# Optimization experiments

Hardware: AMD Instinct MI355X
Metric: run time of the kernel (lower is better)

The kernel has to match this reference:

```python
import jax, jax.numpy as jnp
from jax import lax

D_MODEL = 1024
BATCH = 32
SEQ = 2048
DEPTH = 2
DEC_BATCH = 16
DEC_SEQ = 2048

GRID_W = 64
ROPE_THETA = 10000.0
EPS = 1e-6
NEG = -1e30
Q_BLOCK = 128
HEAD_DIM = 64
N_BRANCH = 4
BRANCH_W = 256
A_HEADS = 4
A_NOPE = 64
A_ROPE = 32
A_V = 64
A_Q_LORA = 256
A_KV_LORA = 128
A_IN = A_Q_LORA + A_KV_LORA + A_ROPE
B_HEADS = 4
B_KV = 2
B_IN = (B_HEADS + 2 * B_KV) * HEAD_DIM
C_HEADS = 4
C_KV = 2
C_WINDOW = 128
C_BLOCK = 128
C_IN = (C_HEADS + 2 * C_KV) * HEAD_DIM
D_HEADS = 4
D_KV = 2
D_GROUPS = ((128, 1), (512, 4), (2048, 16))
D_BLOCK = 64
D_GROUP_IN = (D_HEADS + 2 * D_KV) * HEAD_DIM
D_IN = len(D_GROUPS) * D_GROUP_IN
GATE_IN = N_BRANCH * BRANCH_W
MERGE_IN = N_BRANCH * D_MODEL
N_IN = A_IN + B_IN + C_IN + D_IN + GATE_IN + MERGE_IN


def _split_cols(a, sizes):
    idx, acc = [], 0
    for s in sizes[:-1]:
        acc += s
        idx.append(acc)
    return jnp.split(a, idx, axis=-1)


def _rms_norm(x, g):
    xf = x.astype(jnp.float32)
    y = xf * lax.rsqrt(jnp.mean(xf * xf, axis=-1, keepdims=True) + EPS)
    return (y * g.astype(jnp.float32)).astype(x.dtype)


def _rope(x, pos):
    d = x.shape[-1]
    half = d // 2
    freqs = ROPE_THETA ** (-jnp.arange(half, dtype=jnp.float32) * 2.0 / d)
    ang = pos.astype(jnp.float32)[:, None] * freqs[None, :]
    ang = ang.reshape((ang.shape[0],) + (1,) * (x.ndim - 3) + (half,))
    cos, sin = jnp.cos(ang), jnp.sin(ang)
    xf = x.astype(jnp.float32)
    x1, x2 = xf[..., :half], xf[..., half:]
    return jnp.concatenate([x1 * cos - x2 * sin, x1 * sin + x2 * cos], axis=-1).astype(x.dtype)


def _axial_rope(x, rows, cols):
    half = x.shape[-1] // 2
    return jnp.concatenate([_rope(x[..., :half], rows), _rope(x[..., half:], cols)], axis=-1)


def _dense_attention(q, k, v, scale):
    bn, t = q.shape[:2]
    nb = t // Q_BLOCK
    qb = jnp.moveaxis(q.reshape((bn, nb, Q_BLOCK) + q.shape[2:]), 1, 0)

    def one(qblk):
        s = jnp.einsum('bqhgd,bkhd->bhgqk', qblk, k, preferred_element_type=jnp.float32) * scale
        p = jax.nn.softmax(s, axis=-1)
        return jnp.einsum('bhgqk,bkhd->bqhgd', p.astype(v.dtype), v)

    o = lax.map(one, qb)
    return jnp.moveaxis(o, 0, 1).reshape((bn, t) + o.shape[3:])


def _banded_attention(q, k, v, window, block, scale):
    bn, length = q.shape[:2]
    nb = -(-length // block)
    lp = nb * block
    qp = jnp.pad(q, ((0, 0), (0, lp - length)) + ((0, 0),) * (q.ndim - 2))
    kpad = ((0, 0), (block, lp - length + block), (0, 0), (0, 0))
    kb = jnp.pad(k, kpad).reshape((bn, nb + 2, block) + k.shape[2:])
    vb = jnp.pad(v, kpad).reshape((bn, nb + 2, block) + v.shape[2:])
    kw = jnp.concatenate([kb[:, :-2], kb[:, 1:-1], kb[:, 2:]], axis=2)
    vw = jnp.concatenate([vb[:, :-2], vb[:, 1:-1], vb[:, 2:]], axis=2)
    qb = qp.reshape((bn, nb, block) + q.shape[2:])

    def one(args):
        qblk, kblk, vblk, i = args
        qpos = i * block + jnp.arange(block)
        kpos = (i - 1) * block + jnp.arange(3 * block)
        valid = (jnp.abs(qpos[:, None] - kpos[None, :]) <= window) & (kpos[None, :] >= 0) & (kpos[None, :] < length)
        s = jnp.einsum('bqhgd,bkhd->bhgqk', qblk, kblk, preferred_element_type=jnp.float32) * scale
        s = jnp.where(valid, s, NEG)
        lse = jax.nn.logsumexp(s, axis=-1)
        p = jnp.exp(s - lse[..., None])
        o = jnp.einsum('bhgqk,bkhd->bqhgd', p.astype(vblk.dtype), vblk)
        return o, jnp.moveaxis(lse, 3, 1)

    o, lse = lax.map(one, (jnp.moveaxis(qb, 1, 0), jnp.moveaxis(kw, 1, 0), jnp.moveaxis(vw, 1, 0), jnp.arange(nb)))
    o = jnp.moveaxis(o, 0, 1).reshape((bn, lp) + o.shape[3:])[:, :length]
    lse = jnp.moveaxis(lse, 0, 1).reshape((bn, lp) + lse.shape[3:])[:, :length]
    return o, lse


def _mla_mixer(h, pos, q_a_norm, w_q_up, kv_a_norm, w_kv_up):
    bn, t = h.shape[:2]
    q_lat, kv_lat, k_rope = _split_cols(h, [A_Q_LORA, A_KV_LORA, A_ROPE])
    q = (_rms_norm(q_lat, q_a_norm) @ w_q_up).reshape(bn, t, A_HEADS, A_NOPE + A_ROPE)
    kv = (_rms_norm(kv_lat, kv_a_norm) @ w_kv_up).reshape(bn, t, A_HEADS, A_NOPE + A_V)
    q = jnp.concatenate([q[..., :A_NOPE], _rope(q[..., A_NOPE:], pos)], axis=-1)
    k_r = _rope(k_rope[:, :, None, :], pos)
    k = jnp.concatenate([kv[..., :A_NOPE], jnp.broadcast_to(k_r, (bn, t, A_HEADS, A_ROPE))], axis=-1)
    v = kv[..., A_NOPE:]
    o = _dense_attention(q[:, :, :, None, :], k, v, (A_NOPE + A_ROPE) ** -0.5)
    return o.reshape(bn, t, A_HEADS * A_V)


def _axial_gqa_mixer(h, rows, cols, q_norm, k_norm):
    bn, t = h.shape[:2]
    q, k, v = _split_cols(h, [B_HEADS * HEAD_DIM, B_KV * HEAD_DIM, B_KV * HEAD_DIM])
    q = _axial_rope(_rms_norm(q.reshape(bn, t, B_HEADS, HEAD_DIM), q_norm), rows, cols)
    k = _axial_rope(_rms_norm(k.reshape(bn, t, B_KV, HEAD_DIM), k_norm), rows, cols)
    q = q.reshape(bn, t, B_KV, B_HEADS // B_KV, HEAD_DIM)
    v = v.reshape(bn, t, B_KV, HEAD_DIM)
    o = _dense_attention(q, k, v, HEAD_DIM ** -0.5)
    return o.reshape(bn, t, B_HEADS * HEAD_DIM)


def _sink_window_mixer(h, pos, sink):
    bn, t = h.shape[:2]
    g = C_HEADS // C_KV
    q, k, v = _split_cols(h, [C_HEADS * HEAD_DIM, C_KV * HEAD_DIM, C_KV * HEAD_DIM])
    q = _rope(q.reshape(bn, t, C_HEADS, HEAD_DIM), pos).reshape(bn, t, C_KV, g, HEAD_DIM)
    k = _rope(k.reshape(bn, t, C_KV, HEAD_DIM), pos)
    v = v.reshape(bn, t, C_KV, HEAD_DIM)
    o, lse = _banded_attention(q, k, v, C_WINDOW, C_BLOCK, HEAD_DIM ** -0.5)
    lse_tot = jnp.logaddexp(lse, sink.astype(jnp.float32).reshape(C_KV, g))
    o = o * jnp.exp(lse - lse_tot)[..., None].astype(o.dtype)
    return o.reshape(bn, t, C_HEADS * HEAD_DIM)


def _dilated_mixer(h, pos):
    bn, t = h.shape[:2]
    g = D_HEADS // D_KV
    outs, lses = [], []
    for gi, (window, dil) in enumerate(D_GROUPS):
        hg = h[..., gi * D_GROUP_IN:(gi + 1) * D_GROUP_IN]
        q, k, v = _split_cols(hg, [D_HEADS * HEAD_DIM, D_KV * HEAD_DIM, D_KV * HEAD_DIM])
        q = _rope(q.reshape(bn, t, D_HEADS, HEAD_DIM), pos).reshape(bn, t, D_KV, g, HEAD_DIM)
        k = _rope(k.reshape(bn, t, D_KV, HEAD_DIM), pos)
        v = v.reshape(bn, t, D_KV, HEAD_DIM)

        def to_strided(a, dil=dil):
            rest = a.shape[2:]
            a = a.reshape((bn, t // dil, dil) + rest)
            return jnp.moveaxis(a, 2, 1).reshape((bn * dil, t // dil) + rest)

        def from_strided(a, dil=dil):
            rest = a.shape[2:]
            a = a.reshape((bn, dil, t // dil) + rest)
            return jnp.moveaxis(a, 1, 2).reshape((bn, t) + rest)

        o, lse = _banded_attention(to_strided(q), to_strided(k), to_strided(v), window // (2 * dil), D_BLOCK, HEAD_DIM ** -0.5)
        outs.append(from_strided(o))
        lses.append(from_strided(lse))
    w = jax.nn.softmax(jnp.stack(lses, axis=0), axis=0)
    o = jnp.einsum('nbthg,nbthgd->bthgd', w.astype(outs[0].dtype), jnp.stack(outs, axis=0))
    return o.reshape(bn, t, D_HEADS * HEAD_DIM)


def _layer(x, pos, rows, cols, norm_g, w_in, a_q_norm, w_q_up, a_kv_norm, w_kv_up,
           b_q_norm, b_k_norm, c_sink, w_branch, w_out):
    bn, t = x.shape[:2]
    xn = _rms_norm(x, norm_g)
    h = xn @ w_in
    h_a, h_b, h_c, h_d, z, mg = _split_cols(h, [A_IN, B_IN, C_IN, D_IN, GATE_IN, MERGE_IN])
    ys = [
        _mla_mixer(h_a, pos, a_q_norm, w_q_up, a_kv_norm, w_kv_up),
        _axial_gqa_mixer(h_b, rows, cols, b_q_norm, b_k_norm),
        _sink_window_mixer(h_c, pos, c_sink),
        _dilated_mixer(h_d, pos),
    ]
    merged = jnp.zeros_like(x)
    for i in range(N_BRANCH):
        yi = ys[i] * jax.nn.silu(z[..., i * BRANCH_W:(i + 1) * BRANCH_W])
        gi = jax.nn.sigmoid(mg[..., i * D_MODEL:(i + 1) * D_MODEL])
        merged = merged + gi * (yi @ w_branch[i])
    return x + merged @ w_out


def _trunk(x, norm_in, w_in, a_q_norm, w_q_up, a_kv_norm, w_kv_up,
           b_q_norm, b_k_norm, c_sink, w_branch, w_out, final_norm):
    t = x.shape[1]
    rows_n = t // GRID_W
    pos = jnp.arange(t)
    rows = jnp.repeat(jnp.arange(rows_n), GRID_W)
    cols = jnp.tile(jnp.arange(GRID_W), rows_n)
    for l in range(DEPTH):
        x = _layer(x, pos, rows, cols, norm_in[l], w_in[l], a_q_norm[l], w_q_up[l], a_kv_norm[l], w_kv_up[l],
                   b_q_norm[l], b_k_norm[l], c_sink[l], w_branch[l], w_out[l])
    return _rms_norm(x, final_norm)


def setup_inputs(seed: int = 0) -> dict:
    key = jax.random.key(seed)
    ks = jax.random.split(key, 16)
    f = jnp.float32

    def gain(k, shape):
        return jnp.ones(shape, f) + 0.02 * jax.random.normal(k, shape, f)

    return {
        'x_prompt': jax.random.normal(ks[0], (BATCH, SEQ, D_MODEL), f),
        'x_sample': jax.random.normal(ks[1], (DEC_BATCH, DEC_SEQ, D_MODEL), f),
        'norm_in': gain(ks[2], (DEPTH, D_MODEL)),
        'w_in': jax.random.normal(ks[3], (DEPTH, D_MODEL, N_IN), f) * D_MODEL ** -0.5,
        'a_q_norm': gain(ks[4], (DEPTH, A_Q_LORA)),
        'w_q_up': jax.random.normal(ks[5], (DEPTH, A_Q_LORA, A_HEADS * (A_NOPE + A_ROPE)), f) * A_Q_LORA ** -0.5,
        'a_kv_norm': gain(ks[6], (DEPTH, A_KV_LORA)),
        'w_kv_up': jax.random.normal(ks[7], (DEPTH, A_KV_LORA, A_HEADS * (A_NOPE + A_V)), f) * A_KV_LORA ** -0.5,
        'b_q_norm': gain(ks[8], (DEPTH, HEAD_DIM)),
        'b_k_norm': gain(ks[9], (DEPTH, HEAD_DIM)),
        'c_sink': 0.5 * jax.random.normal(ks[10], (DEPTH, C_HEADS), f),
        'w_branch': jax.random.normal(ks[11], (DEPTH, N_BRANCH, BRANCH_W, D_MODEL), f) * BRANCH_W ** -0.5,
        'w_out': jax.random.normal(ks[12], (DEPTH, D_MODEL, D_MODEL), f) * D_MODEL ** -0.5,
        'final_norm': gain(ks[13], (D_MODEL,)),
    }


def reference(x_prompt, x_sample, norm_in, w_in, a_q_norm, w_q_up, a_kv_norm, w_kv_up,
              b_q_norm, b_k_norm, c_sink, w_branch, w_out, final_norm):
    y_prompt = _trunk(x_prompt, norm_in, w_in, a_q_norm, w_q_up, a_kv_norm, w_kv_up,
                      b_q_norm, b_k_norm, c_sink, w_branch, w_out, final_norm)
    y_sample = _trunk(x_sample, norm_in, w_in, a_q_norm, w_q_up, a_kv_norm, w_kv_up,
                      b_q_norm, b_k_norm, c_sink, w_branch, w_out, final_norm)
    return (y_prompt, y_sample)
```

## Files before the change

### kernel.hip

```cpp
#include <hip/hip_runtime.h>
#include <hip/hip_cooperative_groups.h>
#include <cstdio>
namespace cg = cooperative_groups;

#define LAS __attribute__((address_space(3)))
#define DI __device__ __forceinline__
typedef unsigned short bf16_t;
typedef short bf16x8 __attribute__((ext_vector_type(8)));
typedef short s16x4 __attribute__((ext_vector_type(4)));
typedef float f32x4 __attribute__((ext_vector_type(4)));
typedef float f32x16 __attribute__((ext_vector_type(16)));
typedef unsigned u32x4 __attribute__((ext_vector_type(4)));
typedef unsigned u32x2 __attribute__((ext_vector_type(2)));
typedef float f32x2_t __attribute__((ext_vector_type(2)));
typedef __bf16 bf16x2_t __attribute__((ext_vector_type(2)));

DI unsigned cvtpk(float lo, float hi) { f32x2_t v = {lo, hi}; bf16x2_t b = __builtin_convertvector(v, bf16x2_t); return __builtin_bit_cast(unsigned, b); }
DI float bflo(unsigned w) { return __uint_as_float(w << 16); }
DI float bfhi(unsigned w) { return __uint_as_float(w & 0xffff0000u); }
DI float fexp2(float x) { return __builtin_amdgcn_exp2f(x); }
DI float sigmoidf_(float x) { return __builtin_amdgcn_rcpf(1.f + fexp2(-1.4426950408889634f * x)); }
DI u32x4 pack8(const float* v) { u32x4 w; w.x = cvtpk(v[0], v[1]); w.y = cvtpk(v[2], v[3]); w.z = cvtpk(v[4], v[5]); w.w = cvtpk(v[6], v[7]); return w; }

template <class Tp> DI Tp* launder(Tp* p) { unsigned long long v = (unsigned long long)p; asm volatile("" : "+s"(v)); return (Tp*)v; }
// ... 423 lines not shown
    if (type == 1) { const int s = map_mg(n); return p.in[3][((size_t)l * 1024 + k) * NIN + s] * p.in[2][l * 1024 + k]; }
    if (type == 2) return p.in[11][(((size_t)l * 4 + sub) * 256 + k) * 1024 + n];
    if (type == 3) return p.in[12][((size_t)l * 1024 + k) * 1024 + n];
    const int G = n >> 5, c = n & 31;
    if (G < 12) {
        if (k >= 256) return 0.f;
        const int qc = (G < 8) ? 96 * (G >> 1) + 32 * (G & 1) + c : 96 * (G - 8) + 64 + c;
        return p.in[5][((size_t)l * 256 + k) * 384 + qc] * p.in[4][l * 256 + k];
    }
    if (G < 28) {
        if (k < 256) return 0.f;
        const int Gp = (G < 20) ? G - 12 : G - 20;
        const int kc = 128 * (Gp >> 1) + 32 * (Gp & 1) + c + ((G < 20) ? 0 : 64);
        return p.in[7][((size_t)l * 128 + (k - 256)) * 512 + kc] * p.in[6][l * 128 + (k - 256)];
    }
    return 0.f;
}
#define CTX() unsigned char* ws = launder(p.ws); const int S = launder(p.spc); const int Mc = S * T; const WS w = make_ws((size_t)Mc); (void)ws; (void)w; (void)Mc
DI void phase0(int wv, const Params& p, LAS unsigned char* lds) {
    CTX();
    const int tid = get_tid(wv);
    LAS bf16_t* tile = (LAS bf16_t*)lds;
    constexpr int N0 = 2048, N1 = 2048, N2 = 512, N3 = 512, N4 = 192, NT = N0 + N1 + N2 + N3 + N4;
    for (int it = blockIdx.x; it < NT; it += gridDim.x) {
        int type, l, sub = 0, tn, tk, K; bf16_t* dst;
        if (it < N0) { type = 0; l = it >> 10; const int r = it & 1023; tn = r >> 4; tk = r & 15; K = 1024; dst = (bf16_t*)(ws + w.WinT) + (size_t)l * 4096 * 1024; }
        else if (it < N0 + N1) { const int i2 = it - N0; type = 1; l = i2 >> 10; const int r = i2 & 1023; tn = r >> 4; tk = r & 15; K = 1024; dst = (bf16_t*)(ws + w.WmgT) + (size_t)l * 4096 * 1024; }
        else if (it < N0 + N1 + N2) { const int i2 = it - N0 - N1; type = 2; l = i2 >> 8; sub = (i2 >> 6) & 3; const int r = i2 & 63; tn = r >> 2; tk = r & 3; K = 256; dst = (bf16_t*)(ws + w.WbT) + ((size_t)l * 4 + sub) * 1024 * 256; }
        else if (it < N0 + N1 + N2 + N3) { const int i2 = it - N0 - N1 - N2; type = 3; l = i2 >> 8; const int r = i2 & 255; tn = r >> 4; tk = r & 15; K = 1024; dst = (bf16_t*)(ws + w.WoutT) + (size_t)l * 1024 * 1024; }
        else { const int i2 = it - N0 - N1 - N2 - N3; type = 4; l = i2 / 96; const int r = i2 % 96; tn = r / 6; tk = r % 6; K = 384; dst = (bf16_t*)(ws + w.WupT) + (size_t)l * 1024 * 384; }
        const int n0 = tn * 64, k0 = tk * 64;
#pragma unroll
        for (int j = 0; j < 8; ++j) {
            const int nl = tid & 63, kl = (tid >> 6) + 8 * j;
            const float v = wsrc(p, type, l, sub, n0 + nl, k0 + kl);
            tile[nl * 72 + kl] = (bf16_t)(cvtpk(v, 0.f) & 0xffffu);
        }
        __syncthreads();
        { const int nl = tid >> 3, ks = tid & 7;
          const u32x4 v = *(const LAS u32x4*)(tile + nl * 72 + 8 * ks);
          *(u32x4*)(dst + (size_t)(n0 + nl) * K + k0 + 8 * ks) = v; }
        __syncthreads();
    }
}

DI float wave_sum(float v) { v += shx(v, 1); v += shx(v, 2); v += shx(v, 4); v += shx(v, 8); v += shx(v, 16); v += shx(v, 32); return v; }
DI void phase_prep(int wv, const float* xa, const float* xb, size_t split, size_t grow0, bf16_t* XB, int Mc) {
    const int tidl = get_tid(wv); const int lane = tidl & 63, wave = tidl >> 6;
    for (int row = blockIdx.x * 8 + wave; row < Mc; row += gridDim.x * 8) {
        const f32x4* s = (const f32x4*)row_ptr(xa, xb, split, grow0 + row);
        f32x4 v[4]; float ss = 0.f;
#pragma unroll
        for (int i = 0; i < 4; ++i) { v[i] = s[lane + 64 * i]; ss += v[i][0] * v[i][0] + v[i][1] * v[i][1] + v[i][2] * v[i][2] + v[i][3] * v[i][3]; }
        ss = wave_sum(ss);
        const float rstd = __builtin_amdgcn_rsqf(ss * (1.f / 1024.f) + EPS);
#pragma unroll
        for (int i = 0; i < 4; ++i) { u32x2 w; w.x = cvtpk(v[i][0] * rstd, v[i][1] * rstd); w.y = cvtpk(v[i][2] * rstd, v[i][3] * rstd); *(u32x2*)(XB + (size_t)row * 1024 + 4 * (lane + 64 * i)) = w; }
    }
}
DI void phase_final(int wv, float* io  , const float* g, int Mc) {
    const int tidl = get_tid(wv); const int lane = tidl & 63, wave = tidl >> 6;
    for (int row = blockIdx.x * 8 + wave; row < Mc; row += gridDim.x * 8) {
        f32x4* s = (f32x4*)(io + (size_t)row * 1024);
        f32x4 v[4]; float ss = 0.f;
#pragma unroll
        for (int i = 0; i < 4; ++i) { v[i] = s[lane + 64 * i]; ss += v[i][0] * v[i][0] + v[i][1] * v[i][1] + v[i][2] * v[i][2] + v[i][3] * v[i][3]; }
        ss = wave_sum(ss);
        const float rstd = 1.0f / sqrtf(ss * (1.f / 1024.f) + EPS);
#pragma unroll
        for (int i = 0; i < 4; ++i) { const f32x4 gg = ((const f32x4*)g)[lane + 64 * i]; s[lane + 64 * i] = v[i] * rstd * gg; }
    }
}

#define GAS __attribute__((address_space(1)))
DI u32x4 gld16(const void* p) { return *(const GAS u32x4*)(unsigned long long)p; }
DI float max3f(float a, float b, float c) { float r; asm("v_max3_f32 %0, %1, %2, %3" : "=v"(r) : "v"(a), "v"(b), "v"(c)); return r; }
DI int crow(int r, int h) { return (r & 3) + 8 * (r >> 2) + 4 * h; }
DI s16x4 vtr(const LAS unsigned char* p) { return __builtin_bit_cast(s16x4, __builtin_amdgcn_ds_read_tr16_b64_v4i16((LAS s16x4*)p)); }
DI bf16x8 packp(const f32x16& x, int s) {
    u32x4 w; w.x = cvtpk(x[8 * s], x[8 * s + 1]); w.y = cvtpk(x[8 * s + 2], x[8 * s + 3]); w.z = cvtpk(x[8 * s + 4], x[8 * s + 5]); w.w = cvtpk(x[8 * s + 6], x[8 * s + 7]);
    return __builtin_bit_cast(bf16x8, w);
}

struct ADesc { int type;
               const bf16_t *Q, *K, *V; int qs, ks, vs, kt0, kt1, qpos0, window;
               bf16_t* dst; const bf16_t* gate; float* lse; int qh; };
struct ACtx { unsigned char* ws; int S, wave; };
DI ADesc attn_decode(int it, const ACtx& cx) {
    unsigned char* ws = launder(cx.ws); const int S = launder(cx.S), wave = cx.wave; const size_t Mc = (size_t)S * T; const WS w = make_ws(Mc);
    const int nA = S * 32, nB = S * 32, nC = S * 32, ntot = S * 192;
    ADesc d; d.type = 0; d.Q = d.K = d.V = nullptr; d.qs = d.ks = d.vs = 0; d.kt0 = d.kt1 = 0; d.qpos0 = 0; d.window = 0; d.dst = nullptr; d.gate = nullptr; d.lse = nullptr; d.qh = 0;
    if (it >= ntot) return d;
    bf16_t* YG = (bf16_t*)(ws + w.YG); const bf16_t* ZS = (const bf16_t*)(ws + w.ZS);
    if (it < nA) {
        const int b = it >> 5, rem = it & 31, head = rem >> 3, qt = rem & 7;
        const int t0 = 256 * qt + 32 * wave; const size_t row0 = (size_t)b * T, rw0 = row0 + t0;
        d.type = 1;
        d.Q = (const bf16_t*)(ws + w.QA) + (rw0 * 4 + head) * 96; d.qs = 384;
        d.K = (const bf16_t*)(ws + w.KA) + (row0 * 4 + head) * 96; d.ks = 384;
        d.V = (const bf16_t*)(ws + w.VA) + (row0 * 4 + head) * 64; d.vs = 256;
        d.kt0 = 0; d.kt1 = 32;
        d.dst = YG + rw0 * 256 + head * 64; d.gate = ZS + rw0 * 1024 + head * 64; d.qh = head;
    } else if (it < nA + nB + nC) {
        const bool isC = it >= nA + nB;
        const int i2 = it - nA - (isC ? nB : 0);
        const int b = i2 >> 5, rem = i2 & 31, kvh = rem >> 4, qt = rem & 15;
        const int qh = 2 * kvh + (wave >> 2), t0 = 128 * qt + 32 * (wave & 3); const size_t row0 = (size_t)b * T, rw0 = row0 + t0;
        d.type = isC ? 3 : 2;
        d.Q = (const bf16_t*)(ws + (isC ? w.QC : w.QB)) + (rw0 * 4 + qh) * 64; d.qs = 256;
        d.K = (const bf16_t*)(ws + (isC ? w.KC : w.KB)) + (row0 * 2 + kvh) * 64; d.ks = 128;
        d.V = (const bf16_t*)(ws + (isC ? w.VC : w.VB)) + (row0 * 2 + kvh) * 64; d.vs = 128;
        d.qh = qh;
        if (!isC) { d.kt0 = 0; d.kt1 = 32; d.dst = YG + (Mc + rw0) * 256 + qh * 64; d.gate = ZS + rw0 * 1024 + 256 + qh * 64; }
        else { int k0 = 2 * qt - 2, k1 = 2 * qt + 4; if (k0 < 0) k0 = 0; if (k1 > 32) k1 = 32;
               d.kt0 = k0; d.kt1 = k1; d.qpos0 = t0; d.window = 128; d.dst = YG + (2 * Mc + rw0) * 256 + qh * 64; d.gate = ZS + rw0 * 1024 + 512 + qh * 64; }
    } else {
        const int i2 = it - nA - nB - nC;
        const int b = i2 / 96, rem = i2 % 96, g = rem >> 5, rem2 = rem & 31, kvh = rem2 >> 4, qt = rem2 & 15;
        const int Ls = 2048 >> (2 * g);
        const int tp0 = 128 * qt, sb = tp0 & ~(Ls - 1), u0 = tp0 - sb;
        const int qh = 2 * kvh + (wave >> 2), wq = 32 * (wave & 3); const size_t row0 = (size_t)b * T, rw0 = row0 + tp0 + wq;
        d.type = 4;
        d.Q = (const bf16_t*)(ws + w.QD) + (size_t)g * Mc * 256 + (rw0 * 4 + qh) * 64; d.qs = 256;
        d.K = (const bf16_t*)(ws + w.KD) + (size_t)g * Mc * 128 + ((row0 + sb) * 2 + kvh) * 64; d.ks = 128;
        d.V = (const bf16_t*)(ws + w.VD) + (size_t)g * Mc * 128 + ((row0 + sb) * 2 + kvh) * 64; d.vs = 128;
        int k0 = (u0 >> 6) - 1, k1 = (u0 >> 6) + 3; if (k0 < 0) k0 = 0; if (k1 > (Ls >> 6)) k1 = (Ls >> 6);
        d.kt0 = k0; d.kt1 = k1; d.qpos0 = u0 + wq; d.window = 64; d.qh = qh;
        d.dst = (bf16_t*)(ws + w.OD) + (size_t)g * Mc * 256 + rw0 * 256 + qh * 64;
        d.lse = (float*)(ws + w.LSE) + (size_t)g * Mc * 4 + rw0 * 4 + qh;
    }
    return d;
}

struct AttnPre { bf16x8 q[6]; u32x4 a0, a1, av; };

template <int DQK>
DI void attn_issue(AttnPre& P, int tid, const ADesc& d) {
    constexpr int NDS = DQK / 16, CPR = DQK / 8;
    const int lane = tid & 63, r32 = lane & 31, h = lane >> 5;
    const bf16_t* qp = d.Q + (size_t)r32 * d.qs + 8 * h;
#pragma unroll
    for (int ds = 0; ds < NDS; ++ds) P.q[ds] = __builtin_bit_cast(bf16x8, gld16(qp + 16 * ds));
    const int kr0 = tid / CPR, kc0 = tid % CPR, kr1 = (tid + 512) / CPR, kc1 = (tid + 512) % CPR;
    const bool k2 = (DQK == 96) && (tid < 256);
    const int vr = tid >> 3, vc = tid & 7;
    const bf16_t* kg0 = d.K + (size_t)kr0 * d.ks + kc0 * 8;
    const bf16_t* kg1 = d.K + (size_t)kr1 * d.ks + kc1 * 8;
    const bf16_t* vg = d.V + (size_t)vr * d.vs + vc * 8;
    { const size_t ko = (size_t)d.kt0 * 64 * d.ks, vo = (size_t)d.kt0 * 64 * d.vs;
      P.a0 = gld16(kg0 + ko); if (k2) P.a1 = gld16(kg1 + ko); P.av = gld16(vg + vo); }
}

template <int DQK, bool WIN>
DI void attn_run(int wv, const ACtx& cx, int it, int itn, const AttnPre& P, AttnPre& Pn, LAS unsigned char* lds, f32x16 (&o)[2], float& m_out, float& l_out) {
    const ADesc dsc = attn_decode(it, cx);
    const bf16_t* Kb = dsc.K; const bf16_t* Vb = dsc.V; const int ks = dsc.ks, vs = dsc.vs, kt0 = dsc.kt0, kt1 = dsc.kt1, qpos0 = dsc.qpos0, window = dsc.window;
    constexpr int KP = DQK * 2 + 16, VP = 144, KBYTES = 64 * KP, VBYTES = 64 * VP, BUF = KBYTES + VBYTES, NDS = DQK / 16, CPR = DQK / 8;
    const int tid = get_tid(wv), lane = tid & 63, r32 = lane & 31, h = lane >> 5;
    bf16x8 q[NDS];
#pragma unroll
    for (int ds = 0; ds < NDS; ++ds) q[ds] = P.q[ds];
    const int kr0 = tid / CPR, kc0 = tid % CPR;
    const int kr1 = (tid + 512) / CPR, kc1 = (tid + 512) % CPR;
    const bool k2 = (DQK == 96) && (tid < 256);
    const int vr = tid >> 3, vc = tid & 7;
    const bf16_t* kg0 = Kb + (size_t)kr0 * ks + kc0 * 8;
    const bf16_t* kg1 = Kb + (size_t)kr1 * ks + kc1 * 8;
    const bf16_t* vg = Vb + (size_t)vr * vs + vc * 8;
    const int kl0 = kr0 * KP + kc0 * 16, kl1 = kr1 * KP + kc1 * 16, vl = KBYTES + vr * VP + vc * 16;
    const int kfo = r32 * KP + h * 16;
    const int i16 = lane & 15, qq = i16 >> 2, pp = i16 & 3, blk = (lane >> 4) & 1;
    const int vfo = KBYTES + (4 * h + qq) * VP + 32 * blk + 8 * pp;
#pragma unroll
    for (int i = 0; i < 16; ++i) { o[0][i] = 0.f; o[1][i] = 0.f; }
    float mrun = 0.f, lrun = 0.f; bool first = true;
    f32x16 negm;
#pragma unroll
    for (int i = 0; i < 16; ++i) negm[i] = 0.f;
#define ATTN_BAR() asm volatile("s_waitcnt lgkmcnt(0)\n\ts_barrier" ::: "memory")
    u32x4 rk0, rk1 = (u32x4){0u, 0u, 0u, 0u}, rv;
    u32x4 nk0, nk1 = (u32x4){0u, 0u, 0u, 0u}, nv;
    *(LAS u32x4*)(lds + kl0) = P.a0; if (k2) *(LAS u32x4*)(lds + kl1) = P.a1; *(LAS u32x4*)(lds + vl) = P.av;
    rk0 = P.a0; rv = P.av;
    if (kt0 + 1 < kt1) { const size_t ko = (size_t)(kt0 + 1) * 64 * ks, vo = (size_t)(kt0 + 1) * 64 * vs;
      rk0 = gld16(kg0 + ko); if (k2) rk1 = gld16(kg1 + ko); rv = gld16(vg + vo); }
    nk0 = rk0; nv = rv;
    ATTN_BAR();
    for (int kt = kt0; kt < kt1; ++kt) {
        const int buf = (kt - kt0) & 1;
        const bool more = (kt + 1 < kt1);
        if (kt == kt1 - 1) { const ADesc nd = attn_decode(itn, cx); if (nd.type == 1) attn_issue<96>(Pn, tid, nd); else if (nd.type >= 2) attn_issue<64>(Pn, tid, nd); }
        if (kt + 2 < kt1) { const size_t ko = (size_t)(kt + 2) * 64 * ks, vo = (size_t)(kt + 2) * 64 * vs;
            nk0 = gld16(kg0 + ko); if (k2) nk1 = gld16(kg1 + ko); nv = gld16(vg + vo); }
        bool need = true;
        if (WIN) need = (64 * kt + 63 >= qpos0 - window) && (64 * kt <= qpos0 + 31 + window);
        if (need) {
            const LAS unsigned char* base = lds + buf * BUF;
            bf16x8 kf0[NDS], kf1[NDS];
#pragma unroll
            for (int ds = 0; ds < NDS; ++ds) {
                kf0[ds] = *(const LAS bf16x8*)(base + kfo + ds * 32);
                kf1[ds] = *(const LAS bf16x8*)(base + kfo + 32 * KP + ds * 32);
            }
            f32x16 p0 = __builtin_amdgcn_mfma_f32_32x32x16_bf16(kf0[0], q[0], negm, 0, 0, 0);
            f32x16 p1 = __builtin_amdgcn_mfma_f32_32x32x16_bf16(kf1[0], q[0], negm, 0, 0, 0);
#pragma unroll
            for (int ds = 1; ds < NDS; ++ds) {
                p0 = __builtin_amdgcn_mfma_f32_32x32x16_bf16(kf0[ds], q[ds], p0, 0, 0, 0);
                p1 = __builtin_amdgcn_mfma_f32_32x32x16_bf16(kf1[ds], q[ds], p1, 0, 0, 0);
            }
            s16x4 vlo[4][2], vhi[4][2];
#pragma unroll
            for (int k4 = 0; k4 < 4; ++k4)
#pragma unroll
                for (int db = 0; db < 2; ++db) {
                    vlo[k4][db] = vtr(base + vfo + (16 * k4) * VP + 64 * db);
                    vhi[k4][db] = vtr(base + vfo + (16 * k4 + 8) * VP + 64 * db);
                }
            if (WIN) {
                const int qp_ = qpos0 + r32, kb_ = 64 * kt + 4 * h;
#pragma unroll
                for (int r = 0; r < 16; ++r) {
                    const int kk = kb_ + (r & 3) + 8 * (r >> 2);
                    int d0 = qp_ - kk; d0 = d0 < 0 ? -d0 : d0;
                    int d1 = qp_ - kk - 32; d1 = d1 < 0 ? -d1 : d1;
                    if (d0 > window) p0[r] = -1e30f;
                    if (d1 > window) p1[r] = -1e30f;
                }
            }
            float mxa = max3f(p0[0], p0[1], p1[0]), mxb = max3f(p0[2], p0[3], p1[1]);
            mxa = max3f(mxa, p1[2], p1[3]);
#pragma unroll
            for (int r = 4; r < 16; r += 4) { mxa = max3f(mxa, p0[r], p0[r + 1]); mxb = max3f(mxb, p0[r + 2], p0[r + 3]); mxa = max3f(mxa, p1[r], p1[r + 1]); mxb = max3f(mxb, p1[r + 2], p1[r + 3]); }
            float mx = max3f(mxa, mxb, mxb);
            mx = max3f(mx, shx(mx, 32), mx);
            if (first || __any(mx > 8.0f)) {
                const float d = first ? (WIN ? fmaxf(mx, -1e20f) : mx) : fmaxf(mx, 0.f);
                const float alpha = first ? 1.f : fexp2(-d);
                mrun += d;
                first = false;
#pragma unroll
                for (int i = 0; i < 16; ++i) { negm[i] = -mrun; p0[i] -= d; p1[i] -= d; o[0][i] *= alpha; o[1][i] *= alpha; }
                lrun *= alpha;
            }
            float ls = 0.f;
#pragma unroll
            for (int r = 0; r < 16; ++r) { p0[r] = fexp2(p0[r]); p1[r] = fexp2(p1[r]); ls += p0[r] + p1[r]; }
            lrun += ls;
#pragma unroll
            for (int k4 = 0; k4 < 4; ++k4) {
                const bf16x8 pf = packp((k4 < 2) ? p0 : p1, k4 & 1);
#pragma unroll
                for (int db = 0; db < 2; ++db) {
                    const bf16x8 vf = __builtin_shufflevector(vlo[k4][db], vhi[k4][db], 0, 1, 2, 3, 4, 5, 6, 7);
                    o[db] = __builtin_amdgcn_mfma_f32_32x32x16_bf16(vf, pf, o[db], 0, 0, 0);
                }
            }
        }
        if (more) { LAS unsigned char* nb = lds + (buf ^ 1) * BUF;
            *(LAS u32x4*)(nb + kl0) = rk0; if (k2) *(LAS u32x4*)(nb + kl1) = rk1; *(LAS u32x4*)(nb + vl) = rv; }
        ATTN_BAR();
        rk0 = nk0; rk1 = nk1; rv = nv;
    }
    m_out = mrun; l_out = lrun + shx(lrun, 32);
}

constexpr int ATTN_STAGE_OFF = 49152, ATTN_STAGE_WAVE = 32 * 144;
DI void attn_store(const f32x16 (&o)[2], float inv, bf16_t* d0, int dstride, const bf16_t* g0, int gstride, int lane, LAS unsigned char* stage) {
    const int r32 = lane & 31, h = lane >> 5;
#pragma unroll
    for (int db = 0; db < 2; ++db)
#pragma unroll
        for (int g = 0; g < 4; ++g) {
            const int d = 32 * db + 8 * g + 4 * h;
            u32x2 w; w.x = cvtpk(o[db][4 * g] * inv, o[db][4 * g + 1] * inv); w.y = cvtpk(o[db][4 * g + 2] * inv, o[db][4 * g + 3] * inv);
            *(LAS u32x2*)(stage + r32 * 144 + d * 2) = w;
        }
    asm volatile("s_waitcnt lgkmcnt(0)" ::: "memory");
    const int row = lane >> 1, half = lane & 1;
    u32x4 v[4];
#pragma unroll
    for (int i = 0; i < 4; ++i) v[i] = *(const LAS u32x4*)(stage + row * 144 + half * 64 + 16 * i);
    if (g0) {
        const bf16_t* gp = g0 + (size_t)row * gstride + half * 32;
#pragma unroll
        for (int i = 0; i < 4; ++i) {
            const u32x4 z = gld16(gp + 8 * i);
#pragma unroll
            for (int k = 0; k < 4; ++k) v[i][k] = cvtpk(bflo(v[i][k]) * bflo(z[k]), bfhi(v[i][k]) * bfhi(z[k]));
        }
    }
    bf16_t* dp = d0 + (size_t)row * dstride + half * 32;
#pragma unroll
    for (int i = 0; i < 4; ++i) *(u32x4*)(dp + 8 * i) = v[i];
    asm volatile("s_waitcnt lgkmcnt(0)" ::: "memory");
}

DI void phase_attn(int wv, const Params& p, int layer, LAS unsigned char* lds) {
    const int tidl = get_tid(wv); const int wave = __builtin_amdgcn_readfirstlane(tidl >> 6), lane = tidl & 63, r32 = lane & 31, h = lane >> 5;
    ACtx cx; cx.ws = launder(p.ws); cx.S = launder(p.spc); cx.wave = wave;
    const int ntot = cx.S * 192;
    LAS unsigned char* stage = lds + ATTN_STAGE_OFF + wave * ATTN_STAGE_WAVE;
    const int Gb = gridDim.x, vcu = (Gb % 8 == 0) ? ((int)blockIdx.x % 8) * (Gb / 8) + (int)blockIdx.x / 8 : (int)blockIdx.x;
    AttnPre P;
    { const ADesc d0 = attn_decode(vcu, cx); if (d0.type == 1) attn_issue<96>(P, tidl, d0); else if (d0.type >= 2) attn_issue<64>(P, tidl, d0); }
    for (int it = vcu; it < ntot; it += Gb) {
        const int ty = attn_decode(it, cx).type;
        AttnPre Pn = P;
        f32x16 o[2]; float mr, lr;
        if (ty == 1) attn_run<96, false>(wv, cx, it, it + Gb, P, Pn, lds, o, mr, lr);
        else if (ty == 2) attn_run<64, false>(wv, cx, it, it + Gb, P, Pn, lds, o, mr, lr);
        else attn_run<64, true>(wv, cx, it, it + Gb, P, Pn, lds, o, mr, lr);
        const ADesc e = attn_decode(it, cx);
        float lt = lr;
        if (ty == 3) lt += fexp2(p.in[10][layer * 4 + e.qh] * LOG2E - mr);
        attn_store(o, __builtin_amdgcn_rcpf(lt), e.dst, 256, e.gate, 1024, lane, stage);
        if (ty == 4 && h == 0) e.lse[(size_t)r32 * 4] = mr + __builtin_amdgcn_logf(lr);
        P = Pn;
    }
}

DI void phase_dcombine(int wv, const Params& p) {
    unsigned char* ws = launder(p.ws); const int S = launder(p.spc); const size_t Mc = (size_t)S * T; const WS w = make_ws(Mc);
    const bf16_t* OD = (const bf16_t*)(ws + w.OD); const float* LSE = (const float*)(ws + w.LSE);
    const bf16_t* ZS = (const bf16_t*)(ws + w.ZS); bf16_t* YG = (bf16_t*)(ws + w.YG) + 3 * Mc * 256;
    const size_t total = Mc * 32;
    for (size_t idx = (size_t)blockIdx.x * 512 + get_tid(wv); idx < total; idx += (size_t)gridDim.x * 512) {
        const size_t row = idx >> 5; const int hd = (int)(idx & 31), head = hd >> 3, c8 = hd & 7;
        const int pos = (int)(row & 2047); const size_t rb = row - pos;
        const size_t r1 = rb + ((pos & 3) << 9) + (pos >> 2), r2 = rb + ((pos & 15) << 7) + (pos >> 4);
        const float l0 = LSE[row * 4 + head], l1 = LSE[Mc * 4 + r1 * 4 + head], l2 = LSE[2 * Mc * 4 + r2 * 4 + head];
        const float mx = fmaxf(l0, fmaxf(l1, l2));
        float w0 = fexp2(l0 - mx), w1 = fexp2(l1 - mx), w2 = fexp2(l2 - mx);
        const float inv = __builtin_amdgcn_rcpf(w0 + w1 + w2); w0 *= inv; w1 *= inv; w2 *= inv;
        const u32x4 a = *(const u32x4*)(OD + row * 256 + head * 64 + c8 * 8);
        const u32x4 b = *(const u32x4*)(OD + Mc * 256 + r1 * 256 + head * 64 + c8 * 8);
        const u32x4 c = *(const u32x4*)(OD + 2 * Mc * 256 + r2 * 256 + head * 64 + c8 * 8);
        const u32x4 z = *(const u32x4*)(ZS + row * 1024 + 768 + head * 64 + c8 * 8);
        u32x4 r;
#pragma unroll
        for (int i = 0; i < 4; ++i) {
            const float lo = (w0 * bflo(a[i]) + w1 * bflo(b[i]) + w2 * bflo(c[i])) * bflo(z[i]);
            const float hi = (w0 * bfhi(a[i]) + w1 * bfhi(b[i]) + w2 * bfhi(c[i])) * bfhi(z[i]);
            r[i] = cvtpk(lo, hi);
        }
        *(u32x4*)(YG + row * 256 + head * 64 + c8 * 8) = r;
    }
}


#define XB_TMO      128
#define XB_XCNT(j)  (256  + 64 * (j))
#define XB_XSUB(j)  (1280 + 64 * (j))
#define XB_XGEN(j)  (2304 + 64 * (j))
#define XB_TOP      3328
#define XB_TOPGEN   3392
#define XCD_BAR_WORDS 3456
#define XB_SPIN_CAP (1u << 20)
DI unsigned xb_ld(unsigned* p) { return __hip_atomic_load(p, __ATOMIC_RELAXED, __HIP_MEMORY_SCOPE_AGENT); }
DI unsigned xb_add(unsigned* p, unsigned v) { return __hip_atomic_fetch_add(p, v, __ATOMIC_RELAXED, __HIP_MEMORY_SCOPE_AGENT); }
DI unsigned xb_xcc_id() { return (unsigned)__builtin_amdgcn_s_getreg((3 << 11) | 20) & 0xFu; }
#define XB_SPIN(cond, bar) do { unsigned _sp = 0; while (cond) { __builtin_amdgcn_s_sleep(1); \
    if ((++_sp & 255u) == 0u) { if (xb_ld(&(bar)[XB_TMO])) break; if (_sp > XB_SPIN_CAP) { atomicAdd(&(bar)[XB_TMO], 1u); break; } } } } while (0)
DI void xcd_barrier_complete(unsigned* bar, unsigned x, unsigned& nloc, unsigned& nx) {
    const unsigned G = gridDim.x;
    unsigned sum, cnt, mine, sp = 0u;
    for (;;) {
        sum = 0u; cnt = 0u; mine = 0u;
#pragma unroll
        for (unsigned j = 0; j < 16; ++j) { const unsigned c = xb_ld(&bar[XB_XCNT(j)]); sum += c; cnt += (c > 0u) ? 1u : 0u; mine = (j == x) ? c : mine; }
        if (sum == G) break;
        __builtin_amdgcn_s_sleep(1);
        if ((++sp & 255u) == 0u) { if (xb_ld(&bar[XB_TMO])) break; if (sp > XB_SPIN_CAP) { atomicAdd(&bar[XB_TMO], 1u); break; } }
    }
    nloc = mine > 0u ? mine : 1u; nx = cnt > 0u ? cnt : 1u;
}
DI void xcd_barrier(int wv, unsigned* bar0, volatile LAS unsigned* st) {
    asm volatile("s_waitcnt vmcnt(0)" ::: "memory");
    __syncthreads();
    if (get_tid(wv) == 0) {
        unsigned* bar = launder(bar0);
        const unsigned x = xb_xcc_id();
        __builtin_amdgcn_s_waitcnt(0);
        unsigned nloc = st[0], nx = st[1];
        if (nloc == 0u) { xcd_barrier_complete(bar, x, nloc, nx); st[0] = nloc; st[1] = nx; }
        const unsigned old = xb_add(&bar[XB_XSUB(x)], 1u);
        const unsigned gen = old / nloc;
        if (old + 1u == (gen + 1u) * nloc) {
            __builtin_amdgcn_fence(__ATOMIC_RELEASE, "agent");
            asm volatile("s_waitcnt vmcnt(0)" ::: "memory");
            const unsigned og = xb_add(&bar[XB_TOP], 1u);
            const unsigned tg = og / nx;
            if (og + 1u == (tg + 1u) * nx) xb_add(&bar[XB_TOPGEN], 1u);
            else XB_SPIN(xb_ld(&bar[XB_TOPGEN]) == tg, bar);
            __builtin_amdgcn_fence(__ATOMIC_ACQUIRE, "agent");
            xb_add(&bar[XB_XGEN(x)], 1u);
            asm volatile("s_waitcnt vmcnt(0)" ::: "memory");
        } else {
            XB_SPIN(xb_ld(&bar[XB_XGEN(x)]) == gen, bar);
            __builtin_amdgcn_fence(__ATOMIC_ACQUIRE, "agent");
            asm volatile("s_waitcnt vmcnt(0)" ::: "memory");
// ... 104 lines not shown
```

Before: 7.462 ms.

## Drop cross-item attention prefetch, inline work decode, pad V tile and raise MFMA priority

Removes the descriptor struct and the prefetch of the next work item's Q/K/V, which was issued during the last KV tile. Each work item is now decoded inline in phase_attn and loads its own Q and first K/V tile at the start of attn_run. The V LDS row pitch grows from 144 to 192 bytes (stage offset moved to fit), s_setprio is raised around the QK MFMA chain, and an ATTN_TYPES macro is added to mask branch types. This cuts register pressure and decode overhead, but each item now starts with a global-load latency stall.

After: 7.394 ms (median of 2 runs). About the same (-0.9%).

```diff
diff --git a/kernel.hip b/kernel.hip
--- a/kernel.hip
+++ b/kernel.hip
@@ -529,84 +529,15 @@
     return __builtin_bit_cast(bf16x8, w);
 }
 
-struct ADesc { int type;
-               const bf16_t *Q, *K, *V; int qs, ks, vs, kt0, kt1, qpos0, window;
-               bf16_t* dst; const bf16_t* gate; float* lse; int qh; };
-struct ACtx { unsigned char* ws; int S, wave; };
-DI ADesc attn_decode(int it, const ACtx& cx) {
-    unsigned char* ws = launder(cx.ws); const int S = launder(cx.S), wave = cx.wave; const size_t Mc = (size_t)S * T; const WS w = make_ws(Mc);
-    const int nA = S * 32, nB = S * 32, nC = S * 32, ntot = S * 192;
-    ADesc d; d.type = 0; d.Q = d.K = d.V = nullptr; d.qs = d.ks = d.vs = 0; d.kt0 = d.kt1 = 0; d.qpos0 = 0; d.window = 0; d.dst = nullptr; d.gate = nullptr; d.lse = nullptr; d.qh = 0;
-    if (it >= ntot) return d;
-    bf16_t* YG = (bf16_t*)(ws + w.YG); const bf16_t* ZS = (const bf16_t*)(ws + w.ZS);
-    if (it < nA) {
-        const int b = it >> 5, rem = it & 31, head = rem >> 3, qt = rem & 7;
-        const int t0 = 256 * qt + 32 * wave; const size_t row0 = (size_t)b * T, rw0 = row0 + t0;
-        d.type = 1;
-        d.Q = (const bf16_t*)(ws + w.QA) + (rw0 * 4 + head) * 96; d.qs = 384;
-        d.K = (const bf16_t*)(ws + w.KA) + (row0 * 4 + head) * 96; d.ks = 384;
-        d.V = (const bf16_t*)(ws + w.VA) + (row0 * 4 + head) * 64; d.vs = 256;
-        d.kt0 = 0; d.kt1 = 32;
-        d.dst = YG + rw0 * 256 + head * 64; d.gate = ZS + rw0 * 1024 + head * 64; d.qh = head;
-    } else if (it < nA + nB + nC) {
-        const bool isC = it >= nA + nB;
-        const int i2 = it - nA - (isC ? nB : 0);
-        const int b = i2 >> 5, rem = i2 & 31, kvh = rem >> 4, qt = rem & 15;
-        const int qh = 2 * kvh + (wave >> 2), t0 = 128 * qt + 32 * (wave & 3); const size_t row0 = (size_t)b * T, rw0 = row0 + t0;
-        d.type = isC ? 3 : 2;
-        d.Q = (const bf16_t*)(ws + (isC ? w.QC : w.QB)) + (rw0 * 4 + qh) * 64; d.qs = 256;
-        d.K = (const bf16_t*)(ws + (isC ? w.KC : w.KB)) + (row0 * 2 + kvh) * 64; d.ks = 128;
-        d.V = (const bf16_t*)(ws + (isC ? w.VC : w.VB)) + (row0 * 2 + kvh) * 64; d.vs = 128;
-        d.qh = qh;
-        if (!isC) { d.kt0 = 0; d.kt1 = 32; d.dst = YG + (Mc + rw0) * 256 + qh * 64; d.gate = ZS + rw0 * 1024 + 256 + qh * 64; }
-        else { int k0 = 2 * qt - 2, k1 = 2 * qt + 4; if (k0 < 0) k0 = 0; if (k1 > 32) k1 = 32;
-               d.kt0 = k0; d.kt1 = k1; d.qpos0 = t0; d.window = 128; d.dst = YG + (2 * Mc + rw0) * 256 + qh * 64; d.gate = ZS + rw0 * 1024 + 512 + qh * 64; }
-    } else {
-        const int i2 = it - nA - nB - nC;
-        const int b = i2 / 96, rem = i2 % 96, g = rem >> 5, rem2 = rem & 31, kvh = rem2 >> 4, qt = rem2 & 15;
-        const int Ls = 2048 >> (2 * g);
-        const int tp0 = 128 * qt, sb = tp0 & ~(Ls - 1), u0 = tp0 - sb;
-        const int qh = 2 * kvh + (wave >> 2), wq = 32 * (wave & 3); const size_t row0 = (size_t)b * T, rw0 = row0 + tp0 + wq;
-        d.type = 4;
-        d.Q = (const bf16_t*)(ws + w.QD) + (size_t)g * Mc * 256 + (rw0 * 4 + qh) * 64; d.qs = 256;
-        d.K = (const bf16_t*)(ws + w.KD) + (size_t)g * Mc * 128 + ((row0 + sb) * 2 + kvh) * 64; d.ks = 128;
-        d.V = (const bf16_t*)(ws + w.VD) + (size_t)g * Mc * 128 + ((row0 + sb) * 2 + kvh) * 64; d.vs = 128;
-        int k0 = (u0 >> 6) - 1, k1 = (u0 >> 6) + 3; if (k0 < 0) k0 = 0; if (k1 > (Ls >> 6)) k1 = (Ls >> 6);
-        d.kt0 = k0; d.kt1 = k1; d.qpos0 = u0 + wq; d.window = 64; d.qh = qh;
-        d.dst = (bf16_t*)(ws + w.OD) + (size_t)g * Mc * 256 + rw0 * 256 + qh * 64;
-        d.lse = (float*)(ws + w.LSE) + (size_t)g * Mc * 4 + rw0 * 4 + qh;
-    }
-    return d;
-}
-
-struct AttnPre { bf16x8 q[6]; u32x4 a0, a1, av; };
-
-template <int DQK>
-DI void attn_issue(AttnPre& P, int tid, const ADesc& d) {
-    constexpr int NDS = DQK / 16, CPR = DQK / 8;
-    const int lane = tid & 63, r32 = lane & 31, h = lane >> 5;
-    const bf16_t* qp = d.Q + (size_t)r32 * d.qs + 8 * h;
-#pragma unroll
-    for (int ds = 0; ds < NDS; ++ds) P.q[ds] = __builtin_bit_cast(bf16x8, gld16(qp + 16 * ds));
-    const int kr0 = tid / CPR, kc0 = tid % CPR, kr1 = (tid + 512) / CPR, kc1 = (tid + 512) % CPR;
-    const bool k2 = (DQK == 96) && (tid < 256);
-    const int vr = tid >> 3, vc = tid & 7;
-    const bf16_t* kg0 = d.K + (size_t)kr0 * d.ks + kc0 * 8;
-    const bf16_t* kg1 = d.K + (size_t)kr1 * d.ks + kc1 * 8;
-    const bf16_t* vg = d.V + (size_t)vr * d.vs + vc * 8;
-    { const size_t ko = (size_t)d.kt0 * 64 * d.ks, vo = (size_t)d.kt0 * 64 * d.vs;
-      P.a0 = gld16(kg0 + ko); if (k2) P.a1 = gld16(kg1 + ko); P.av = gld16(vg + vo); }
-}
-
 template <int DQK, bool WIN>
-DI void attn_run(int wv, const ACtx& cx, int it, int itn, const AttnPre& P, AttnPre& Pn, LAS unsigned char* lds, f32x16 (&o)[2], float& m_out, float& l_out) {
-    const ADesc dsc = attn_decode(it, cx);
-    const bf16_t* Kb = dsc.K; const bf16_t* Vb = dsc.V; const int ks = dsc.ks, vs = dsc.vs, kt0 = dsc.kt0, kt1 = dsc.kt1, qpos0 = dsc.qpos0, window = dsc.window;
-    constexpr int KP = DQK * 2 + 16, VP = 144, KBYTES = 64 * KP, VBYTES = 64 * VP, BUF = KBYTES + VBYTES, NDS = DQK / 16, CPR = DQK / 8;
+DI void attn_run(int wv, const bf16_t* Qrow0, int qs, const bf16_t* Kb, int ks, const bf16_t* Vb, int vs,
+                 int kt0, int kt1, int qpos0, int window, LAS unsigned char* lds, f32x16 (&o)[2], float& m_out, float& l_out) {
+    constexpr int KP = DQK * 2 + 16, VP = 192  , KBYTES = 64 * KP, VBYTES = 64 * VP, BUF = KBYTES + VBYTES, NDS = DQK / 16, CPR = DQK / 8;
     const int tid = get_tid(wv), lane = tid & 63, r32 = lane & 31, h = lane >> 5;
     bf16x8 q[NDS];
-#pragma unroll
-    for (int ds = 0; ds < NDS; ++ds) q[ds] = P.q[ds];
+    { const bf16_t* qp = Qrow0 + (size_t)r32 * qs + 8 * h;
+#pragma unroll
+      for (int ds = 0; ds < NDS; ++ds) q[ds] = __builtin_bit_cast(bf16x8, gld16(qp + 16 * ds)); }
     const int kr0 = tid / CPR, kc0 = tid % CPR;
     const int kr1 = (tid + 512) / CPR, kc1 = (tid + 512) % CPR;
     const bool k2 = (DQK == 96) && (tid < 256);
@@ -627,8 +558,9 @@
 #define ATTN_BAR() asm volatile("s_waitcnt lgkmcnt(0)\n\ts_barrier" ::: "memory")
     u32x4 rk0, rk1 = (u32x4){0u, 0u, 0u, 0u}, rv;
     u32x4 nk0, nk1 = (u32x4){0u, 0u, 0u, 0u}, nv;
-    *(LAS u32x4*)(lds + kl0) = P.a0; if (k2) *(LAS u32x4*)(lds + kl1) = P.a1; *(LAS u32x4*)(lds + vl) = P.av;
-    rk0 = P.a0; rv = P.av;
+    { const size_t ko = (size_t)kt0 * 64 * ks, vo = (size_t)kt0 * 64 * vs;
+      rk0 = gld16(kg0 + ko); if (k2) rk1 = gld16(kg1 + ko); rv = gld16(vg + vo);
+      *(LAS u32x4*)(lds + kl0) = rk0; if (k2) *(LAS u32x4*)(lds + kl1) = rk1; *(LAS u32x4*)(lds + vl) = rv; }
     if (kt0 + 1 < kt1) { const size_t ko = (size_t)(kt0 + 1) * 64 * ks, vo = (size_t)(kt0 + 1) * 64 * vs;
       rk0 = gld16(kg0 + ko); if (k2) rk1 = gld16(kg1 + ko); rv = gld16(vg + vo); }
     nk0 = rk0; nv = rv;
@@ -636,7 +568,6 @@
     for (int kt = kt0; kt < kt1; ++kt) {
         const int buf = (kt - kt0) & 1;
         const bool more = (kt + 1 < kt1);
-        if (kt == kt1 - 1) { const ADesc nd = attn_decode(itn, cx); if (nd.type == 1) attn_issue<96>(Pn, tid, nd); else if (nd.type >= 2) attn_issue<64>(Pn, tid, nd); }
         if (kt + 2 < kt1) { const size_t ko = (size_t)(kt + 2) * 64 * ks, vo = (size_t)(kt + 2) * 64 * vs;
             nk0 = gld16(kg0 + ko); if (k2) nk1 = gld16(kg1 + ko); nv = gld16(vg + vo); }
         bool need = true;
@@ -649,6 +580,7 @@
                 kf0[ds] = *(const LAS bf16x8*)(base + kfo + ds * 32);
                 kf1[ds] = *(const LAS bf16x8*)(base + kfo + 32 * KP + ds * 32);
             }
+            __builtin_amdgcn_s_setprio(1);
             f32x16 p0 = __builtin_amdgcn_mfma_f32_32x32x16_bf16(kf0[0], q[0], negm, 0, 0, 0);
             f32x16 p1 = __builtin_amdgcn_mfma_f32_32x32x16_bf16(kf1[0], q[0], negm, 0, 0, 0);
 #pragma unroll
@@ -656,6 +588,7 @@
                 p0 = __builtin_amdgcn_mfma_f32_32x32x16_bf16(kf0[ds], q[ds], p0, 0, 0, 0);
                 p1 = __builtin_amdgcn_mfma_f32_32x32x16_bf16(kf1[ds], q[ds], p1, 0, 0, 0);
             }
+            __builtin_amdgcn_s_setprio(0);
             s16x4 vlo[4][2], vhi[4][2];
 #pragma unroll
             for (int k4 = 0; k4 < 4; ++k4)
@@ -712,7 +645,7 @@
     m_out = mrun; l_out = lrun + shx(lrun, 32);
 }
 
-constexpr int ATTN_STAGE_OFF = 49152, ATTN_STAGE_WAVE = 32 * 144;
+constexpr int ATTN_STAGE_OFF = 53248, ATTN_STAGE_WAVE = 32 * 144;
 DI void attn_store(const f32x16 (&o)[2], float inv, bf16_t* d0, int dstride, const bf16_t* g0, int gstride, int lane, LAS unsigned char* stage) {
     const int r32 = lane & 31, h = lane >> 5;
 #pragma unroll
@@ -744,26 +677,61 @@
 }
 
 DI void phase_attn(int wv, const Params& p, int layer, LAS unsigned char* lds) {
+    unsigned char* ws = launder(p.ws); const int S = launder(p.spc); const size_t Mc = (size_t)S * T; const WS w = make_ws(Mc);
     const int tidl = get_tid(wv); const int wave = __builtin_amdgcn_readfirstlane(tidl >> 6), lane = tidl & 63, r32 = lane & 31, h = lane >> 5;
-    ACtx cx; cx.ws = launder(p.ws); cx.S = launder(p.spc); cx.wave = wave;
-    const int ntot = cx.S * 192;
+    const int nA = S * 32, nB = S * 32, nC = S * 32, nD = S * 96, ntot = nA + nB + nC + nD;
+    bf16_t* YG = (bf16_t*)(ws + w.YG); const bf16_t* ZS = (const bf16_t*)(ws + w.ZS);
     LAS unsigned char* stage = lds + ATTN_STAGE_OFF + wave * ATTN_STAGE_WAVE;
+#ifndef ATTN_TYPES
+#define ATTN_TYPES 15
+#endif
     const int Gb = gridDim.x, vcu = (Gb % 8 == 0) ? ((int)blockIdx.x % 8) * (Gb / 8) + (int)blockIdx.x / 8 : (int)blockIdx.x;
-    AttnPre P;
-    { const ADesc d0 = attn_decode(vcu, cx); if (d0.type == 1) attn_issue<96>(P, tidl, d0); else if (d0.type >= 2) attn_issue<64>(P, tidl, d0); }
     for (int it = vcu; it < ntot; it += Gb) {
-        const int ty = attn_decode(it, cx).type;
-        AttnPre Pn = P;
         f32x16 o[2]; float mr, lr;
-        if (ty == 1) attn_run<96, false>(wv, cx, it, it + Gb, P, Pn, lds, o, mr, lr);
-        else if (ty == 2) attn_run<64, false>(wv, cx, it, it + Gb, P, Pn, lds, o, mr, lr);
-        else attn_run<64, true>(wv, cx, it, it + Gb, P, Pn, lds, o, mr, lr);
-        const ADesc e = attn_decode(it, cx);
-        float lt = lr;
-        if (ty == 3) lt += fexp2(p.in[10][layer * 4 + e.qh] * LOG2E - mr);
-        attn_store(o, __builtin_amdgcn_rcpf(lt), e.dst, 256, e.gate, 1024, lane, stage);
-        if (ty == 4 && h == 0) e.lse[(size_t)r32 * 4] = mr + __builtin_amdgcn_logf(lr);
-        P = Pn;
+        { const int ty = (it < nA) ? 1 : (it < nA + nB) ? 2 : (it < nA + nB + nC) ? 4 : 8; if (!(ATTN_TYPES & ty)) continue; }
+        if (it < nA) {
+            const int b = it >> 5, rem = it & 31, head = rem >> 3, qt = rem & 7;
+            const int t0 = 256 * qt + 32 * wave; const size_t row0 = (size_t)b * T;
+            const bf16_t* Q = (const bf16_t*)(ws + w.QA) + ((row0 + t0) * 4 + head) * 96;
+            const bf16_t* K = (const bf16_t*)(ws + w.KA) + (row0 * 4 + head) * 96;
+            const bf16_t* V = (const bf16_t*)(ws + w.VA) + (row0 * 4 + head) * 64;
+            attn_run<96, false>(wv, Q, 384, K, 384, V, 256, 0, 32, 0, 0, lds, o, mr, lr);
+            const size_t rw0 = row0 + t0;
+            attn_store(o, __builtin_amdgcn_rcpf(lr), YG + rw0 * 256 + head * 64, 256, ZS + rw0 * 1024 + head * 64, 1024, lane, stage);
+        } else if (it < nA + nB + nC) {
+            const bool isC = it >= nA + nB;
+            const int i2 = it - nA - (isC ? nB : 0);
+            const int b = i2 >> 5, rem = i2 & 31, kvh = rem >> 4, qt = rem & 15;
+            const int qh = 2 * kvh + (wave >> 2), t0 = 128 * qt + 32 * (wave & 3); const size_t row0 = (size_t)b * T;
+            const bf16_t* Q = (const bf16_t*)(ws + (isC ? w.QC : w.QB)) + ((row0 + t0) * 4 + qh) * 64;
+            const bf16_t* K = (const bf16_t*)(ws + (isC ? w.KC : w.KB)) + (row0 * 2 + kvh) * 64;
+            const bf16_t* V = (const bf16_t*)(ws + (isC ? w.VC : w.VB)) + (row0 * 2 + kvh) * 64;
+            const size_t rw0 = row0 + t0;
+            if (!isC) {
+                attn_run<64, false>(wv, Q, 256, K, 128, V, 128, 0, 32, 0, 0, lds, o, mr, lr);
+                attn_store(o, __builtin_amdgcn_rcpf(lr), YG + (Mc + rw0) * 256 + qh * 64, 256, ZS + rw0 * 1024 + 256 + qh * 64, 1024, lane, stage);
+            } else {
+                int k0 = 2 * qt - 2, k1 = 2 * qt + 4; if (k0 < 0) k0 = 0; if (k1 > 32) k1 = 32;
+                attn_run<64, true>(wv, Q, 256, K, 128, V, 128, k0, k1, t0, 128, lds, o, mr, lr);
+                const float sink = p.in[10][layer * 4 + qh];
+                const float lt = lr + fexp2(sink * LOG2E - mr);
+                attn_store(o, __builtin_amdgcn_rcpf(lt), YG + (2 * Mc + rw0) * 256 + qh * 64, 256, ZS + rw0 * 1024 + 512 + qh * 64, 1024, lane, stage);
+            }
+        } else {
+            const int i2 = it - nA - nB - nC;
+            const int b = i2 / 96, rem = i2 % 96, g = rem >> 5, rem2 = rem & 31, kvh = rem2 >> 4, qt = rem2 & 15;
+            const int Ls = 2048 >> (2 * g);
+            const int tp0 = 128 * qt, sb = tp0 & ~(Ls - 1), u0 = tp0 - sb;
+            const int qh = 2 * kvh + (wave >> 2), wq = 32 * (wave & 3); const size_t row0 = (size_t)b * T;
+            const bf16_t* Q = (const bf16_t*)(ws + w.QD) + (size_t)g * Mc * 256 + ((row0 + tp0 + wq) * 4 + qh) * 64;
+            const bf16_t* K = (const bf16_t*)(ws + w.KD) + (size_t)g * Mc * 128 + ((row0 + sb) * 2 + kvh) * 64;
+            const bf16_t* V = (const bf16_t*)(ws + w.VD) + (size_t)g * Mc * 128 + ((row0 + sb) * 2 + kvh) * 64;
+            int k0 = (u0 >> 6) - 1, k1 = (u0 >> 6) + 3; if (k0 < 0) k0 = 0; if (k1 > (Ls >> 6)) k1 = (Ls >> 6);
+            attn_run<64, true>(wv, Q, 256, K, 128, V, 128, k0, k1, u0 + wq, 64, lds, o, mr, lr);
+            const size_t rw0 = row0 + tp0 + wq; const size_t row = rw0 + r32;
+            attn_store(o, __builtin_amdgcn_rcpf(lr), (bf16_t*)(ws + w.OD) + (size_t)g * Mc * 256 + rw0 * 256 + qh * 64, 256, nullptr, 0, lane, stage);
+            if (h == 0) ((float*)(ws + w.LSE))[(size_t)g * Mc * 4 + row * 4 + qh] = mr + __builtin_amdgcn_logf(lr);
+        }
     }
 }
 
```
